# Kernel optimization log

Hardware: AMD Instinct MI355X
Metric: run time of the kernel (lower is better)

The kernel has to match this reference:

```python
"""Hybrid bidirectional encoder trunk: 2 layers of parallel head groups
(short gated convolution mixer + bidirectional multi-scale retention in chunkwise
recurrent form) sharing one combined input projection and one output projection,
followed by a gated ConvFFN channel mixer; pre-RMSNorm, plain residuals, final RMSNorm.

Inputs:  x (BATCH, SEQ, D_MODEL) float32, positions (BATCH, SEQ) int32, parameters.
Output:  (BATCH, SEQ, D_MODEL).
"""
import jax, jax.numpy as jnp
from jax import lax
import numpy as np

D_MODEL = 4096
BATCH = 4
SEQ = 4096
DEPTH = 2

MIX_WIDTH = D_MODEL
CONV_WIDTH = MIX_WIDTH // 2
CONV_GROUPS = 16
RET_WIDTH = MIX_WIDTH - CONV_WIDTH
RET_HEADS = 8
RET_HEAD_DIM = RET_WIDTH // RET_HEADS
CHUNK = 128
SHORT_CONV = 3
D_FF = 256 * ((8 * D_MODEL // 3 + 255) // 256)
ROPE_BASE = 10000.0
EPS = 1e-6
IN_COLS = 3 * CONV_WIDTH + 4 * RET_WIDTH


def rmsnorm(x, g):
    xf = x.astype(jnp.float32)
    y = xf * lax.rsqrt(jnp.mean(xf * xf, axis=-1, keepdims=True) + EPS)
    return (y * g.astype(jnp.float32)).astype(x.dtype)


def dwconv3(x, w, b):
    xp = jnp.pad(x, ((0, 0), (1, 1), (0, 0)))
    return xp[:, :-2] * w[0] + xp[:, 1:-1] * w[1] + xp[:, 2:] * w[2] + b


def rotary(t, cos, sin):
    t1, t2 = jnp.split(t, 2, axis=-1)
    return jnp.concatenate([t1 * cos - t2 * sin, t2 * cos + t1 * sin], axis=-1)


def bidir_retention(q, k, v, log_gamma):
    """Chunkwise-recurrent bidirectional retention.
    o_n = sum_{m<=n} gf^(n-m) q_n.k_m v_m + sum_{m>n} gb^(m-n) q_n.k_m v_m
    q,k,v (B,S,H,D); log_gamma (2,H) float32 (forward, backward). Returns (B,S,H,D)."""
    b, s, h, d = q.shape
    n = s // CHUNK

    def chunks(t):
        return t.reshape(b, n, CHUNK, h, d).transpose(0, 3, 1, 2, 4)

    q, k, v = chunks(q), chunks(k), chunks(v)
    lf = log_gamma[0][:, None]
    lb = log_gamma[1][:, None]
    pos = jnp.arange(CHUNK, dtype=jnp.float32)
    rel = pos[:, None] - pos[None, :]
    dec = jnp.where(rel >= 0,
                    jnp.exp(lf[:, :, None] * jnp.maximum(rel, 0.0)),
                    jnp.exp(lb[:, :, None] * jnp.maximum(-rel, 0.0)))
    scores = jnp.einsum('bhnid,bhnjd->bhnij', q, k) * dec[None, :, None]
    o = jnp.einsum('bhnij,bhnje->bhnie', scores, v)
    wk_f = jnp.exp(lf * (CHUNK - 1 - pos))
    wk_b = jnp.exp(lb * pos)
    kv_f = jnp.einsum('bhncd,bhnce->bhnde', k * wk_f[None, :, None, :, None], v)
    kv_b = jnp.einsum('bhncd,bhnce->bhnde', k * wk_b[None, :, None, :, None], v)
    g_chunk_f = jnp.exp(lf * CHUNK)[None, :, :, None]
    g_chunk_b = jnp.exp(lb * CHUNK)[None, :, :, None]

    def step_f(state, kv):
        return state * g_chunk_f + kv, state

    def step_b(state, kv):
        return state * g_chunk_b + kv, state

    zeros = jnp.zeros(kv_f.shape[:2] + kv_f.shape[3:], kv_f.dtype)
    _, state_f = lax.scan(step_f, zeros, jnp.moveaxis(kv_f, 2, 0))
    _, state_b = lax.scan(step_b, zeros, jnp.moveaxis(kv_b, 2, 0), reverse=True)
    state_f = jnp.moveaxis(state_f, 0, 2)
    state_b = jnp.moveaxis(state_b, 0, 2)
    wq_f = jnp.exp(lf * (pos + 1.0))[None, :, None, :, None]
    wq_b = jnp.exp(lb * (CHUNK - pos))[None, :, None, :, None]
    o = o + wq_f * jnp.einsum('bhnid,bhnde->bhnie', q, state_f) \
          + wq_b * jnp.einsum('bhnid,bhnde->bhnie', q, state_b)
    return o.transpose(0, 2, 3, 1, 4).reshape(b, s, h, d)


def setup_inputs(seed: int = 0) -> dict:
    key = jax.random.key(seed)
    ks = jax.random.split(key, 18)
    f32 = jnp.float32
    nrm = lambda k, shape, scale: jax.random.normal(k, shape, f32) * scale
    base_logit = jnp.asarray(np.log(2.0 ** (5 + np.arange(RET_HEADS)) - 1.0), f32)
    return {
        "x": nrm(ks[0], (BATCH, SEQ, D_MODEL), 1.0),
        "positions": jnp.broadcast_to(jnp.arange(SEQ, dtype=jnp.int32), (BATCH, SEQ)),
        "norm1_g": 1.0 + nrm(ks[1], (DEPTH, D_MODEL), 0.02),
        "w_in": nrm(ks[2], (DEPTH, D_MODEL, IN_COLS), D_MODEL ** -0.5),
        "conv_a_w": nrm(ks[3], (DEPTH, SHORT_CONV, CONV_WIDTH), SHORT_CONV ** -0.5),
        "conv_a_b": nrm(ks[4], (DEPTH, CONV_WIDTH), 0.02),
        "beta_a": 1.0 + nrm(ks[5], (DEPTH, CONV_WIDTH), 0.02),
        "ret_decay_logit": base_logit + nrm(ks[6], (DEPTH, 2, RET_HEADS), 0.05),
        "ret_gn_g": 1.0 + nrm(ks[7], (DEPTH, RET_WIDTH), 0.02),
        "w_out": nrm(ks[8], (DEPTH, MIX_WIDTH, D_MODEL), MIX_WIDTH ** -0.5),
        "norm2_g": 1.0 + nrm(ks[9], (DEPTH, D_MODEL), 0.02),
        "w_gate": nrm(ks[10], (DEPTH, D_MODEL, D_FF), D_MODEL ** -0.5),
        "w_up": nrm(ks[11], (DEPTH, D_MODEL, D_FF), D_MODEL ** -0.5),
        "ffn_conv_w": nrm(ks[12], (DEPTH, SHORT_CONV, D_FF), SHORT_CONV ** -0.5),
        "ffn_conv_b": nrm(ks[13], (DEPTH, D_FF), 0.02),
        "w_down": nrm(ks[14], (DEPTH, D_FF, D_MODEL), D_FF ** -0.5),
        "norm_f_g": 1.0 + nrm(ks[15], (D_MODEL,), 0.02),
    }


def reference(x, positions, norm1_g, w_in, conv_a_w, conv_a_b, beta_a, ret_decay_logit,
              ret_gn_g, w_out, norm2_g, w_gate, w_up, ffn_conv_w, ffn_conv_b, w_down,
              norm_f_g):
    b, s, _ = x.shape
    half = RET_HEAD_DIM // 2
    inv_freq = ROPE_BASE ** (-jnp.arange(half, dtype=jnp.float32) / half)
    ang = positions.astype(jnp.float32)[..., None] * inv_freq
    cos = jnp.cos(ang)[:, :, None, :].astype(x.dtype)
    sin = jnp.sin(ang)[:, :, None, :].astype(x.dtype)
    split_pts = [CONV_WIDTH, 2 * CONV_WIDTH, 3 * CONV_WIDTH,
                 3 * CONV_WIDTH + RET_WIDTH, 3 * CONV_WIDTH + 2 * RET_WIDTH,
                 3 * CONV_WIDTH + 3 * RET_WIDTH]

    for l in range(DEPTH):
        h = rmsnorm(x, norm1_g[l])
        proj = h @ w_in[l]
        a_b, a_c, a_x, r_q, r_k, r_v, r_g = jnp.split(proj, split_pts, axis=-1)
        ya = a_b * dwconv3(a_c * a_x, conv_a_w[l], conv_a_b[l])
        ya = rmsnorm(ya.reshape(b, s, CONV_GROUPS, CONV_WIDTH // CONV_GROUPS),
                     jnp.ones((), jnp.float32)).reshape(b, s, CONV_WIDTH) * beta_a[l]
        q = rotary(r_q.reshape(b, s, RET_HEADS, RET_HEAD_DIM), cos, sin) * (RET_HEAD_DIM ** -0.5)
        k = rotary(r_k.reshape(b, s, RET_HEADS, RET_HEAD_DIM), cos, sin)
        v = r_v.reshape(b, s, RET_HEADS, RET_HEAD_DIM)
        log_gamma = jax.nn.log_sigmoid(ret_decay_logit[l].astype(jnp.float32))
        o = bidir_retention(q, k, v, log_gamma).astype(jnp.float32)
        mu = jnp.mean(o, axis=-1, keepdims=True)
        var = jnp.mean(jnp.square(o - mu), axis=-1, keepdims=True)
        o = ((o - mu) * lax.rsqrt(var + EPS)).reshape(b, s, RET_WIDTH) * ret_gn_g[l]
        yr = o.astype(x.dtype) * jax.nn.silu(r_g)
        y = jnp.concatenate([ya.astype(x.dtype), yr], axis=-1) @ w_out[l]
        x = x + y
        h = rmsnorm(x, norm2_g[l])
        gate = dwconv3(h @ w_gate[l], ffn_conv_w[l], ffn_conv_b[l])
        x = x + (jax.nn.silu(gate) * (h @ w_up[l])) @ w_down[l]

    return rmsnorm(x, norm_f_g)
```

## Files before the change

kernel.hip:

```cpp
#include <hip/hip_runtime.h>
#include <cstdio>
#include <cstdint>

#ifndef PH_MASK
#define PH_MASK 0x3ff
#endif
#define PHON(k) ((PH_MASK >> (k)) & 1)
#ifndef MK_SPLIT
#define MK_SPLIT 0
#endif

namespace pg8 {
#define PG8_LAS __attribute__((address_space(3)))
typedef unsigned short bf16_t;
typedef short bf16x8 __attribute__((ext_vector_type(8)));
typedef float f32x4 __attribute__((ext_vector_type(4)));
typedef unsigned u32x4 __attribute__((ext_vector_type(4)));
constexpr int BM = 256, BK = 64, HALF = 128, HTB = HALF * BK * 2  , STAGE_BYTES = 8 * HTB, NXCD = 8, WGM = 8;

__host__ __device__ __forceinline__ int lds_byte(int r, int c) { const int st = (r >> 4) * 2 + (c >> 5), rr = r & 15, cc = c & 31, ob = rr * 64 + cc * 2; return st * 1024 + (ob ^ (((ob >> 9) & 1) << 5)); }
__host__ __device__ __forceinline__ void stage_rc(int b, int& R, int& C) { const int st = b / 1024, sb = b % 1024, swz = sb ^ (((sb >> 9) & 1) << 5); R = (st >> 1) * 16 + swz / 64; C = (st & 1) * 32 + (swz % 64) / 2; }
__host__ __device__ __forceinline__ int perm32(int rho) { const int n = rho >> 4, i = rho & 15; return 8 * (i >> 2) + 4 * n + (i & 3); }

struct Unit { int pm, pn; };
struct Gemm { const bf16_t* A; const bf16_t* Bt; int M, N, K; };

struct StaticOrder {
    int nM, nN, nwg, G, c;
    __host__ __device__ void init(int M, int N, int G_, int c_) { nM = M / BM; nN = N / BM; nwg = nM * nN; G = G_; c = c_; }
    __host__ __device__ bool next(int i, Unit& u) const {
        const long L = (long)i * G + c; if (L >= nwg) return false;
        int wgid = (int)L; { const int q = nwg / NXCD, r = nwg % NXCD, xcd = wgid % NXCD, off = wgid / NXCD; wgid = (xcd < r ? xcd * (q + 1) : r * (q + 1) + (xcd - r) * q) + off; }
        const int nig = WGM * nN, gid = wgid / nig, fm = gid * WGM, gsz = (nM - fm) < WGM ? (nM - fm) : WGM;
        u.pm = fm + ((wgid % nig) % gsz); u.pn = (wgid % nig) / gsz; return true;
    }
    __device__ __forceinline__ void a_ready(const Unit&) const {}
    __device__ __forceinline__ void done(const Unit&) const {}
};

__device__ __forceinline__ unsigned cvt_pk_bf16(float lo, float hi) { unsigned r; asm volatile("v_cvt_pk_bf16_f32 %0, %1, %2" : "=v"(r) : "v"(lo), "v"(hi)); return r; }
__device__ __forceinline__ u32x4 pack8(const f32x4 a, const f32x4 b) { u32x4 w; w.x = cvt_pk_bf16(a[0], a[1]); w.y = cvt_pk_bf16(a[2], a[3]); w.z = cvt_pk_bf16(b[0], b[1]); w.w = cvt_pk_bf16(b[2], b[3]); return w; }

struct EpiIn {
    static constexpr bool PERM = true, AFTER_DRAIN = false;
    bf16_t* O; int ldc; const float* rstd; const float* cosb; const float* sinb;
    __device__ __forceinline__ void operator()(const f32x4 (&acc)[2][2][4][2], const Unit& u, int wr, int wc, int fr, int fq) const {
        asm volatile("" : "+v"(fr), "+v"(fq));
        const int row0 = u.pm * BM + wr * 64 + fr, col0 = u.pn * BM + wc * 32 + 8 * fq, typ = u.pn >> 3;
        const bool rot = (typ == 3) || (typ == 5); const float osc = (typ == 3) ? 0.0625f : 1.0f;
#pragma unroll
        for (int ai = 0; ai < 2; ++ai)
#pragma unroll
            for (int m = 0; m < 4; ++m) { const int row = row0 + ai * HALF + m * 16; const float rs = rstd[row]; bf16_t* rowp = O + (size_t)row * ldc + col0;
                if (rot) { const float sc = rs * osc; const float* cp = cosb + (size_t)row * 128 + wc * 32 + 8 * fq; const float* sp = sinb + (size_t)row * 128 + wc * 32 + 8 * fq;
                    const f32x4 c0 = *(const f32x4*)cp, c1 = *(const f32x4*)(cp + 4), s0 = *(const f32x4*)sp, s1 = *(const f32x4*)(sp + 4);
                    const f32x4 a0 = acc[ai][0][m][0] * sc, a1 = acc[ai][0][m][1] * sc, b0 = acc[ai][1][m][0] * sc, b1 = acc[ai][1][m][1] * sc;
                    *(u32x4*)(rowp) = pack8(a0 * c0 - b0 * s0, a1 * c1 - b1 * s1);
                    *(u32x4*)(rowp + HALF) = pack8(b0 * c0 + a0 * s0, b1 * c1 + a1 * s1);
                } else {
#pragma unroll
                    for (int bj = 0; bj < 2; ++bj) *(u32x4*)(rowp + bj * HALF) = pack8(acc[ai][bj][m][0] * rs, acc[ai][bj][m][1] * rs);
                } }
    }
};
struct EpiKV {
    static constexpr bool PERM = true, AFTER_DRAIN = false;
    bf16_t* KFT; bf16_t* KBT; bf16_t* VT; int ldc; const float* rstd; const float* cosT; const float* sinT; const float* lgam;
    __device__ __forceinline__ void operator()(const f32x4 (&acc)[2][2][4][2], const Unit& u, int wr, int wc, int fr, int fq) const {
        asm volatile("" : "+v"(fr), "+v"(fq));
        const int tok0 = u.pn * BM + wc * 32 + 8 * fq;
        if (u.pm < 8) {
            const int h = u.pm; const float lf = lgam[h], lb = lgam[8 + h];
#pragma unroll
            for (int bj = 0; bj < 2; ++bj) { const int tok = tok0 + bj * HALF; const f32x4 r0 = *(const f32x4*)(rstd + tok), r1 = *(const f32x4*)(rstd + tok + 4);
                f32x4 wf0, wf1, wb0, wb1; const int cpos = wc * 32 + 8 * fq;
#pragma unroll
                for (int j = 0; j < 4; ++j) { wf0[j] = __expf(lf * (float)(127 - (cpos + j))); wf1[j] = __expf(lf * (float)(127 - (cpos + 4 + j))); wb0[j] = __expf(lb * (float)(cpos + j)); wb1[j] = __expf(lb * (float)(cpos + 4 + j)); }
#pragma unroll
                for (int m = 0; m < 4; ++m) { const int d = wr * 64 + m * 16 + fr;
                    const float* cp = cosT + (size_t)d * ldc + tok; const float* sp = sinT + (size_t)d * ldc + tok;
                    const f32x4 c0 = *(const f32x4*)cp, c1 = *(const f32x4*)(cp + 4), s0 = *(const f32x4*)sp, s1 = *(const f32x4*)(sp + 4);
                    const f32x4 a0 = acc[0][bj][m][0] * r0, a1 = acc[0][bj][m][1] * r1, b0 = acc[1][bj][m][0] * r0, b1 = acc[1][bj][m][1] * r1;
                    const f32x4 o10 = a0 * c0 - b0 * s0, o11 = a1 * c1 - b1 * s1, o20 = b0 * c0 + a0 * s0, o21 = b1 * c1 + a1 * s1;
                    const size_t off1 = (size_t)(h * 256 + d) * ldc + tok, off2 = off1 + (size_t)128 * ldc;
                    *(u32x4*)(KFT + off1) = pack8(o10 * wf0, o11 * wf1); *(u32x4*)(KFT + off2) = pack8(o20 * wf0, o21 * wf1);
                    *(u32x4*)(KBT + off1) = pack8(o10 * wb0, o11 * wb1); *(u32x4*)(KBT + off2) = pack8(o20 * wb0, o21 * wb1); } }
        } else {
            const int rowb = (u.pm - 8) * BM + wr * 64 + fr;
#pragma unroll
            for (int bj = 0; bj < 2; ++bj) { const int tok = tok0 + bj * HALF; const f32x4 r0 = *(const f32x4*)(rstd + tok), r1 = *(const f32x4*)(rstd + tok + 4);
#pragma unroll
                for (int ai = 0; ai < 2; ++ai)
#pragma unroll
                    for (int m = 0; m < 4; ++m) *(u32x4*)(VT + (size_t)(rowb + ai * HALF + m * 16) * ldc + tok) = pack8(acc[ai][bj][m][0] * r0, acc[ai][bj][m][1] * r1); }
        }
    }
};
struct EpiScale {
    static constexpr bool PERM = true, AFTER_DRAIN = false;
    bf16_t* O; int ldc; const float* rstd;
    __device__ __forceinline__ void operator()(const f32x4 (&acc)[2][2][4][2], const Unit& u, int wr, int wc, int fr, int fq) const {
        asm volatile("" : "+v"(fr), "+v"(fq));
        const int row0 = u.pm * BM + wr * 64 + fr, col0 = u.pn * BM + wc * 32 + 8 * fq;
#pragma unroll
        for (int ai = 0; ai < 2; ++ai)
#pragma unroll
            for (int m = 0; m < 4; ++m) { const int row = row0 + ai * HALF + m * 16; const float rs = rstd[row]; bf16_t* rowp = O + (size_t)row * ldc + col0;
#pragma unroll
                for (int bj = 0; bj < 2; ++bj) *(u32x4*)(rowp + bj * HALF) = pack8(acc[ai][bj][m][0] * rs, acc[ai][bj][m][1] * rs); }
    }
};
struct EpiRes {
    static constexpr bool PERM = true, AFTER_DRAIN = false;
    const float* xin; float* xout; bf16_t* xb; float* part; int ldc;
    __device__ __forceinline__ void operator()(const f32x4 (&acc)[2][2][4][2], const Unit& u, int wr, int wc, int fr, int fq) const {
        asm volatile("" : "+v"(fr), "+v"(fq));
        const int row0 = u.pm * BM + wr * 64 + fr, col0 = u.pn * BM + wc * 32 + 8 * fq;
#pragma unroll
        for (int ai = 0; ai < 2; ++ai)
#pragma unroll
            for (int m = 0; m < 4; ++m) { const int row = row0 + ai * HALF + m * 16; const size_t off = (size_t)row * ldc + col0; float ss = 0.f;
#pragma unroll
// ... 349 lines not shown
        for (int m = gw; m < M; m += NGW) { const float* xr = F_x + (size_t)m * D + 8 * F.lane; f32x4 v[16]; float ss = 0.f;
#pragma unroll
            for (int j = 0; j < 8; ++j) { v[2 * j] = *(const f32x4*)(xr + 512 * j); v[2 * j + 1] = *(const f32x4*)(xr + 512 * j + 4); }
#pragma unroll
            for (int j = 0; j < 16; ++j) ss += (v[j].x * v[j].x + v[j].y * v[j].y) + (v[j].z * v[j].z + v[j].w * v[j].w);
            ss = wave_sum(ss); if (F.lane == 0) F_rstd1[m] = 1.0f / sqrtf(ss * (1.0f / D) + EPS);
            bf16* o = F_XB + (size_t)m * D + 8 * F.lane;
#pragma unroll
            for (int j = 0; j < 8; ++j) *(v4u*)(o + 512 * j) = pg8::pack8(v[2 * j], v[2 * j + 1]); }
        { const int gt = gw * 64 + F.lane, NT = NGW * 64; const int j = gt & 127;
          const float inv = exp2f(-(float)j * (13.287712379549449f / 128.0f));
          for (int idx = gt; idx < M * 128; idx += NT) { const int m = idx >> 7; const float ang = (float)F_pos[m] * inv;
              const double a = (double)ang, k = rint(a * 0.15915494309189535), r = a - k * 6.283185307179586; const float rf = (float)r;
              const float c = cosf(rf), s = sinf(rf);
              F_cosb[idx] = c; F_sinb[idx] = s; F_cosT[(size_t)j * M + m] = c; F_sinT[(size_t)j * M + m] = s; } }
        if (blockIdx.x == 0 && F.tid < DEPTH * 2 * RH) { const float xl = F_dlogit[F.tid]; const float t = __expf(-xl);
            const float ser = t * (1.0f - t * (0.5f - t * (0.33333334f - t * (0.25f - t * 0.2f)))); F_lgam[F.tid] = -((t < 0.04f) ? ser : __logf(1.0f + t)); }
    } else rstd_from_part(F, F_rstd1);
}

__device__ __forceinline__ void mixer_a(Frame& F, int l) {
    const int gw = F.vcu * NWAVES + F.wave, NGW = F.G * NWAVES;
    for (int item = gw; item < (M / 32) * 4; item += NGW) {
        const int t0 = (item >> 2) * 32, c0 = (item & 3) * 512 + F.lane * 8;
        float w0[8], w1[8], w2[8], bb[8], be[8];
        { const float* cw = F_conv_a_w + (size_t)l * 3 * CW + c0; const float* cb = F_conv_a_b + (size_t)l * CW + c0; const float* bt = F_beta_a + (size_t)l * CW + c0;
#pragma unroll
          for (int j = 0; j < 8; ++j) { w0[j] = cw[j]; w1[j] = cw[CW + j]; w2[j] = cw[2 * CW + j]; bb[j] = cb[j]; be[j] = bt[j]; } }
        float pp[8], pc[8], pn[8];
        auto prod = [&](int t, float (&p)[8]) { const bf16* r = F_PROJ + (size_t)t * N1 + c0; float a[8], b[8]; unpack8(*(const v4u*)(r + COL_AC), a); unpack8(*(const v4u*)(r + COL_AX), b);
#pragma unroll
            for (int j = 0; j < 8; ++j) p[j] = a[j] * b[j]; };
        if ((t0 & (SEQ - 1)) == 0) {
#pragma unroll
            for (int j = 0; j < 8; ++j) pp[j] = 0.f;
        } else prod(t0 - 1, pp);
        prod(t0, pc);
        for (int t = t0; t < t0 + 32; ++t) {
            if ((t & (SEQ - 1)) == SEQ - 1) {
#pragma unroll
                for (int j = 0; j < 8; ++j) pn[j] = 0.f;
            } else prod(t + 1, pn);
            float ab[8], y[8]; unpack8(*(const v4u*)(F_PROJ + (size_t)t * N1 + COL_AB + c0), ab); float ss = 0.f;
#pragma unroll
            for (int j = 0; j < 8; ++j) { y[j] = ab[j] * (w0[j] * pp[j] + w1[j] * pc[j] + w2[j] * pn[j] + bb[j]); ss += y[j] * y[j]; }
            ss += __shfl_xor(ss, 1); ss += __shfl_xor(ss, 2); ss += __shfl_xor(ss, 4); ss += __shfl_xor(ss, 8);
            const float r = 1.0f / sqrtf(ss * (1.0f / 128.0f) + EPS);
            v4u o; o.x = pk2(y[0] * r * be[0], y[1] * r * be[1]); o.y = pk2(y[2] * r * be[2], y[3] * r * be[3]); o.z = pk2(y[4] * r * be[4], y[5] * r * be[5]); o.w = pk2(y[6] * r * be[6], y[7] * r * be[7]);
            *(v4u*)(F_YCAT + (size_t)t * D + c0) = o;
#pragma unroll
            for (int j = 0; j < 8; ++j) { pp[j] = pc[j]; pc[j] = pn[j]; }
        }
    }
}

#define MFMA32(a, b, c) __builtin_amdgcn_mfma_f32_32x32x16_bf16((a), (b), (c), 0, 0, 0)
__device__ __forceinline__ void scan_phase(Frame& F, int l) {
    const int gw = F.vcu * NWAVES + F.wave, NGW = F.G * NWAVES, li = F.lane & 31, hh = F.lane >> 5;
    for (int unit = gw; unit < BATCH * RH * 2 * 8 * 4; unit += NGW) {
        const int eq = unit & 3, dblk = (unit >> 2) & 7, dir = (unit >> 5) & 1, h = (unit >> 6) & 7, b = unit >> 9;
        const bf16* KT = (dir ? F_KBT : F_KFT) + (size_t)(h * HD + dblk * 32 + li) * M + (size_t)b * SEQ + 8 * hh;
        const bf16* VT = F_VT + (size_t)(h * HD + eq * 64 + li) * M + (size_t)b * SEQ + 8 * hh;
        bf16* ST = (dir ? F_SBT : F_SFT) + ((size_t)(b * RH + h) * NCH * HD + eq * 64 + li) * HD + dblk * 32 + 4 * hh;
        const float g128 = __expf(128.0f * F_lgam[l * 16 + dir * 8 + h]);
        f32x16 s0, s1;
#pragma unroll
        for (int r = 0; r < 16; ++r) { s0[r] = 0.f; s1[r] = 0.f; }
        for (int step = 0; step < NCH; ++step) {
            const int n = dir ? (NCH - 1 - step) : step;
            bf16* st = ST + (size_t)n * HD * HD;
#pragma unroll
            for (int g = 0; g < 4; ++g) { v2u a; a.x = pk2(s0[4 * g], s0[4 * g + 1]); a.y = pk2(s0[4 * g + 2], s0[4 * g + 3]); *(v2u*)(st + 8 * g) = a;
                v2u c; c.x = pk2(s1[4 * g], s1[4 * g + 1]); c.y = pk2(s1[4 * g + 2], s1[4 * g + 3]); *(v2u*)(st + 32 * HD + 8 * g) = c; }
#pragma unroll
            for (int r = 0; r < 16; ++r) { s0[r] *= g128; s1[r] *= g128; }
            const bf16* kt = KT + n * CHUNK; const bf16* vt = VT + n * CHUNK;
#pragma unroll
            for (int ks = 0; ks < 8; ++ks) { const bf16x8 a = *(const bf16x8*)(kt + 16 * ks), b0 = *(const bf16x8*)(vt + 16 * ks), b1 = *(const bf16x8*)(vt + (size_t)32 * M + 16 * ks);
                s0 = MFMA32(a, b0, s0); s1 = MFMA32(a, b1, s1); }
        }
    }
}

__device__ __forceinline__ void intra_phase(Frame& F, int l) {
    LAS float* red1 = (LAS float*)(F.lds + RING_OFF); LAS float* red2 = red1 + 256;
    const int w = F.wave, ib = w & 3, eh = w >> 2, li = F.lane & 31, hh = F.lane >> 5;
    const float L2E = 1.4426950408889634f;
    for (int unit = F.vcu; unit < BATCH * RH * NCH; unit += F.G) {
        const int n = unit & 31, h = (unit >> 5) & 7, b = unit >> 8;
        int i = 32 * ib + li; asm volatile("" : "+v"(i));
        const int tok0 = b * SEQ + n * CHUNK, tok = tok0 + i;
        const float lf = F_lgam[l * 16 + h], lb = F_lgam[l * 16 + 8 + h];
        const bf16* qp = F_PROJ + (size_t)tok * N1 + COL_Q + h * HD + 8 * hh;
#define QF(s) (*(const bf16x8*)(qp + 16 * (s)))
        bf16x8 pf[4][2];
        { const bf16* kp = F_PROJ + (size_t)(tok0 + li) * N1 + COL_K + h * HD + 8 * hh; const float lf2 = lf * L2E, lb2 = lb * L2E;
#pragma unroll
          for (int jt = 0; jt < 4; ++jt) {
              f32x16 sc;
#pragma unroll
              for (int r = 0; r < 16; ++r) sc[r] = 0.f;
#pragma unroll
              for (int s = 0; s < 16; ++s) { const bf16x8 a = *(const bf16x8*)(kp + (size_t)jt * 32 * N1 + 16 * s); sc = MFMA32(a, QF(s), sc); if (s == 7) asm volatile("" ::: "memory"); }
#pragma unroll
              for (int s2 = 0; s2 < 2; ++s2) {
                  float pv[8];
#pragma unroll
                  for (int jj = 0; jj < 8; ++jj) { const int r = 8 * s2 + jj; const int j = 32 * jt + (r & 3) + 8 * (r >> 2) + 4 * hh; const int dd = i - j;
                      const float e = (dd >= 0) ? lf2 * (float)dd : lb2 * (float)(-dd); pv[jj] = sc[r] * exp2f(e); }
                  v4u pw; pw.x = pk2(pv[0], pv[1]); pw.y = pk2(pv[2], pv[3]); pw.z = pk2(pv[4], pv[5]); pw.w = pk2(pv[6], pv[7]);
                  pf[jt][s2] = __builtin_bit_cast(bf16x8, pw); }
              asm volatile("" ::: "memory"); } }
        f32x16 acc[4];
#pragma unroll
        for (int et = 0; et < 4; ++et)
#pragma unroll
            for (int r = 0; r < 16; ++r) acc[et][r] = 0.f;
        const size_t sbase = ((size_t)(b * RH + h) * NCH + n) * HD * HD + (size_t)(128 * eh + li) * HD + 8 * hh;
        { const bf16* sf = F_SFT + sbase;
#pragma unroll
          for (int et = 0; et < 4; ++et) {
#pragma unroll
              for (int s = 0; s < 16; ++s) { const bf16x8 a = *(const bf16x8*)(sf + et * 32 * HD + 16 * s); acc[et] = MFMA32(a, QF(s), acc[et]); if (s == 7) asm volatile("" ::: "memory"); }
              asm volatile("" ::: "memory"); } }
        { const float ratio = __expf(lf * (float)(i + 1) - lb * (float)(CHUNK - i));
#pragma unroll
          for (int et = 0; et < 4; ++et)
#pragma unroll
              for (int r = 0; r < 16; ++r) acc[et][r] *= ratio; }
        { const bf16* sb = F_SBT + sbase;
#pragma unroll
          for (int et = 0; et < 4; ++et) {
#pragma unroll
              for (int s = 0; s < 16; ++s) { const bf16x8 a = *(const bf16x8*)(sb + et * 32 * HD + 16 * s); acc[et] = MFMA32(a, QF(s), acc[et]); if (s == 7) asm volatile("" ::: "memory"); }
              asm volatile("" ::: "memory"); } }
        { const float wb = __expf(lb * (float)(CHUNK - i));
#pragma unroll
          for (int et = 0; et < 4; ++et)
#pragma unroll
              for (int r = 0; r < 16; ++r) acc[et][r] *= wb; }
        { const bf16* vp = F_VT + (size_t)(h * HD + 128 * eh + li) * M + tok0 + 4 * hh;
#pragma unroll
          for (int et = 0; et < 4; ++et) {
#pragma unroll
              for (int jt = 0; jt < 4; ++jt)
#pragma unroll
                  for (int s2 = 0; s2 < 2; ++s2) { const bf16* vq = vp + (size_t)et * 32 * M + 32 * jt + 16 * s2;
                      const v2u lo = *(const v2u*)vq, hi = *(const v2u*)(vq + 8); v4u aw; aw.x = lo.x; aw.y = lo.y; aw.z = hi.x; aw.w = hi.y;
                      acc[et] = MFMA32(__builtin_bit_cast(bf16x8, aw), pf[jt][s2], acc[et]); }
              asm volatile("" ::: "memory"); } }
#undef QF
        float s = 0.f;
#pragma unroll
        for (int et = 0; et < 4; ++et)
#pragma unroll
            for (int r = 0; r < 16; ++r) s += acc[et][r];
        s += __shfl_xor(s, 32);
        if (hh == 0) red1[w * 32 + li] = s;
        LDS_WAIT(); __syncthreads();
        const float mean = (red1[ib * 32 + li] + red1[(ib + 4) * 32 + li]) * (1.0f / HD);
        float q = 0.f;
#pragma unroll
        for (int et = 0; et < 4; ++et)
#pragma unroll
            for (int r = 0; r < 16; ++r) { const float dlt = acc[et][r] - mean; q += dlt * dlt; }
        q += __shfl_xor(q, 32);
        if (hh == 0) red2[w * 32 + li] = q;
        LDS_WAIT(); __syncthreads();
        const float rstd = 1.0f / sqrtf((red2[ib * 32 + li] + red2[(ib + 4) * 32 + li]) * (1.0f / HD) + EPS);
        { const float* gn = F_gn_g + (size_t)l * RW + h * HD; const bf16* gp = F_PROJ + (size_t)tok * N1 + COL_G + h * HD; bf16* yp = F_YCAT + (size_t)tok * D + CW + h * HD;
#pragma unroll
          for (int et = 0; et < 4; ++et)
#pragma unroll
              for (int g = 0; g < 4; ++g) { const int e4 = 128 * eh + 32 * et + 8 * g + 4 * hh; const f32x4 gv = *(const f32x4*)(gn + e4); const v2u gw2 = *(const v2u*)(gp + e4);
                  const float gt[4] = {bflo(gw2.x), bfhi(gw2.x), bflo(gw2.y), bfhi(gw2.y)}; float y[4];
#pragma unroll
                  for (int j = 0; j < 4; ++j) { const float sg = gt[j] / (1.0f + __expf(-gt[j])); y[j] = (acc[et][4 * g + j] - mean) * rstd * gv[j] * sg; }
                  v2u o; o.x = pk2(y[0], y[1]); o.y = pk2(y[2], y[3]); *(v2u*)(yp + e4) = o; } }
    }
}

__device__ __forceinline__ void act_phase(Frame& F, int l) {
    const int gw = F.vcu * NWAVES + F.wave, NGW = F.G * NWAVES;
    for (int item = gw; item < (M / 32) * 22; item += NGW) {
        const int tb = item / 22, cg = item - tb * 22; const int t0 = tb * 32, c0 = cg * 512 + F.lane * 8;
        if (c0 >= FF) continue;
        float w0[8], w1[8], w2[8], bb[8];
        { const float* cw = F_ffn_w + (size_t)l * 3 * FF + c0; const float* cb = F_ffn_b + (size_t)l * FF + c0;
#pragma unroll
          for (int j = 0; j < 8; ++j) { w0[j] = cw[j]; w1[j] = cw[FF + j]; w2[j] = cw[2 * FF + j]; bb[j] = cb[j]; } }
        float gp[8], gc[8], gn[8];
        if ((t0 & (SEQ - 1)) == 0) {
#pragma unroll
            for (int j = 0; j < 8; ++j) gp[j] = 0.f;
        } else unpack8(*(const v4u*)(F_GU + (size_t)(t0 - 1) * NGU + c0), gp);
        unpack8(*(const v4u*)(F_GU + (size_t)t0 * NGU + c0), gc);
        for (int t = t0; t < t0 + 32; ++t) {
            if ((t & (SEQ - 1)) == SEQ - 1) {
#pragma unroll
                for (int j = 0; j < 8; ++j) gn[j] = 0.f;
            } else unpack8(*(const v4u*)(F_GU + (size_t)(t + 1) * NGU + c0), gn);
            float u[8], y[8]; unpack8(*(const v4u*)(F_GU + (size_t)t * NGU + FF + c0), u);
#pragma unroll
            for (int j = 0; j < 8; ++j) { const float z = w0[j] * gp[j] + w1[j] * gc[j] + w2[j] * gn[j] + bb[j]; y[j] = z / (1.0f + __expf(-z)) * u[j]; }
            v4u o; o.x = pk2(y[0], y[1]); o.y = pk2(y[2], y[3]); o.z = pk2(y[4], y[5]); o.w = pk2(y[6], y[7]);
            *(v4u*)(F_ACT + (size_t)t * FF + c0) = o;
#pragma unroll
            for (int j = 0; j < 8; ++j) { gp[j] = gc[j]; gc[j] = gn[j]; }
        }
    }
}

__device__ __forceinline__ void final_phase(Frame& F) {
    const int gw = F.vcu * NWAVES + F.wave, NGW = F.G * NWAVES;
    for (int m = gw; m < M; m += NGW) {
        const float s = wave_sum(F_part[(size_t)m * 64 + F.lane]); const float rs = 1.0f / sqrtf(s * (1.0f / D) + EPS);
        float* xr = F_out + (size_t)m * D + 4 * F.lane; const float* gr = F_norm_f + 4 * F.lane;
#pragma unroll
        for (int j = 0; j < 16; ++j) { const f32x4 v = *(const f32x4*)(xr + 256 * j), g = *(const f32x4*)(gr + 256 * j); *(f32x4*)(xr + 256 * j) = v * rs * g; }
    }
}

constexpr int PH_PER_LAYER = 9, N_PHASES = DEPTH * PH_PER_LAYER + 1;

__global__ void __launch_bounds__(NWAVES * 64, 2) enc_fwd(Args args) {
    extern __shared__ __attribute__((aligned(16))) unsigned char lds[];
    Frame F;
    F.lds = (LAS unsigned char*)lds;
    volatile LAS unsigned* MISC = (volatile LAS unsigned*)(F.lds + MISC_OFF);
    F.tid = threadIdx.x; F.lane = F.tid & 63; F.wave = __builtin_amdgcn_readfirstlane(F.tid >> 6);
    F.G = gridDim.x; { const int bx = blockIdx.x; F.vcu = (F.G % 8 == 0) ? (bx % 8) * (F.G / 8) + bx / 8 : bx; }
    F.ap = (const __attribute__((address_space(4))) Args*)__builtin_amdgcn_kernarg_segment_ptr();
    unsigned char* ws = args.ws;
    for (int u = F.tid; u < (LDS_BYTES - LDSCTL_OFF) / 4; u += NWAVES * 64) ((LAS unsigned*)(F.lds + LDSCTL_OFF))[u] = 0u;
    __syncthreads();
    XcdBarrier bar; bar.bar = (unsigned*)(ws + WS_CTL) + CW_BAR; bar.x = 0; bar.st = nullptr;
#if !MK_SPLIT
    bar = xcd_barrier_post((unsigned*)(ws + WS_CTL) + CW_BAR, MISC + 8);
#define GRID_BAR() xcd_barrier(bar)
#else
#define GRID_BAR() do {} while (0)
#endif
    const int lo = args.ph_lo, hi = args.ph_hi;
#define IN(k) (lo <= (k) && (k) < hi)
#define SEAM(k) do { if (IN(k) && IN((k) + 1)) GRID_BAR(); } while (0)
    using namespace pg8;
    for (int l = 0; l < DEPTH; ++l) {
        const int pb = l * PH_PER_LAYER;
#define LAUNDER() do { F.tid = threadIdx.x; asm volatile("" : "+v"(F.tid), "+s"(F.ap)); F.lane = F.tid & 63; } while (0)
        if (PHON(0) && IN(pb + 0)) { LAUNDER(); p0_phase(F, l); } SEAM(pb + 0);
        if (PHON(1) && IN(pb + 1)) { LAUNDER();
            { Gemm g{F_XB, F_WIN, M, N1, D}; StaticOrder S; S.init(M, N1, F.G, (int)blockIdx.x); EpiIn E{F_PROJ, N1, F_rstd1, F_cosb, F_sinb};
              gemm_phase<EpiIn, StaticOrder, PG8_ALIGN, PG8_SP2>(F.lds + RING_OFF, g, S, E); }
            { Gemm g{F_WIN + (size_t)COL_K * D, F_XB, 2 * RW, M, D}; StaticOrder S; S.init(2 * RW, M, F.G, (int)blockIdx.x); EpiKV E{F_KFT, F_KBT, F_VT, M, F_rstd1, F_cosT, F_sinT, F_lgam + l * 16};
              gemm_phase<EpiKV, StaticOrder, PG8_ALIGN, PG8_SP2>(F.lds + RING_OFF, g, S, E); }
        } SEAM(pb + 1);
        if (PHON(2) && IN(pb + 2)) { LAUNDER(); mixer_a(F, l); scan_phase(F, l); } SEAM(pb + 2);
        if (PHON(3) && IN(pb + 3)) { LAUNDER(); intra_phase(F, l); } SEAM(pb + 3);
        if (PHON(4) && IN(pb + 4)) { LAUNDER(); Gemm g{F_YCAT, F_WOUT, M, D, D}; StaticOrder S; S.init(M, D, F.G, (int)blockIdx.x); EpiRes E{l == 0 ? F_x : F_out, F_out, F_XB, F_part, D};
            gemm_phase<EpiRes, StaticOrder, PG8_ALIGN, PG8_SP2>(F.lds + RING_OFF, g, S, E); } SEAM(pb + 4);
        if (PHON(5) && IN(pb + 5)) { LAUNDER(); rstd_from_part(F, F_rstd2); } SEAM(pb + 5);
        if (PHON(6) && IN(pb + 6)) { LAUNDER(); Gemm g{F_XB, F_WGU, M, NGU, D}; StaticOrder S; S.init(M, NGU, F.G, (int)blockIdx.x); EpiScale E{F_GU, NGU, F_rstd2};
            gemm_phase<EpiScale, StaticOrder, PG8_ALIGN, PG8_SP2>(F.lds + RING_OFF, g, S, E); } SEAM(pb + 6);
        if (PHON(7) && IN(pb + 7)) { LAUNDER(); act_phase(F, l); } SEAM(pb + 7);
        if (PHON(8) && IN(pb + 8)) { LAUNDER(); Gemm g{F_ACT, F_WDN, M, D, FF}; StaticOrder S; S.init(M, D, F.G, (int)blockIdx.x); EpiRes E{F_out, F_out, F_XB, F_part, D};
            gemm_phase<EpiRes, StaticOrder, PG8_ALIGN, PG8_SP2>(F.lds + RING_OFF, g, S, E); } SEAM(pb + 8);
    }
    if (PHON(9) && IN(N_PHASES - 1)) { LAUNDER(); final_phase(F); }
#undef IN
#undef SEAM
}

extern "C" void kernel_launch(void* const* d_in, const int* in_sizes, int n_in, void* d_out, int out_size, void* d_ws, size_t ws_size, hipStream_t stream) {
    static int grid = 0;
    if (grid == 0) {
        if (n_in != 17 || in_sizes[0] != M * D || out_size != M * D || ws_size < WS_END) { fprintf(stderr, "kernel_launch: unexpected shapes (n_in %d, in0 %d, out %d, ws %zu < %zu?)\n", n_in, n_in > 0 ? in_sizes[0] : -1, out_size, ws_size, (size_t)WS_END); grid = -1; return; }
        int dev = 0, cus = 0, per_cu = 0;
        if (hipGetDevice(&dev) != hipSuccess || hipDeviceGetAttribute(&cus, hipDeviceAttributeMultiprocessorCount, dev) != hipSuccess) { grid = -1; return; }
        if (hipFuncSetAttribute((const void*)enc_fwd, hipFuncAttributeMaxDynamicSharedMemorySize, LDS_BYTES) != hipSuccess) { fprintf(stderr, "kernel_launch: hipFuncSetAttribute failed\n"); grid = -1; return; }
        if (hipOccupancyMaxActiveBlocksPerMultiprocessor(&per_cu, (const void*)enc_fwd, NWAVES * 64, LDS_BYTES) != hipSuccess || per_cu < 1) fprintf(stderr, "kernel_launch: occupancy query reports %d\n", per_cu);
        (void)hipGetLastError();
        grid = cus;
    }
    if (grid < 0) return;
    if (hipMemsetAsync((char*)d_ws + WS_CTL, 0, CTL_ZERO_BYTES, stream) != hipSuccess) { fprintf(stderr, "kernel_launch: memset failed\n"); return; }
    Args a{};
    for (int i = 0; i < 17; ++i) a.in[i] = d_in[i];
    a.out = (float*)d_out; a.ws = (unsigned char*)d_ws;
#if MK_SPLIT
    for (int p = 0; p < N_PHASES; ++p) { a.ph_lo = p; a.ph_hi = p + 1; hipLaunchKernelGGL(enc_fwd, dim3(grid), dim3(NWAVES * 64), LDS_BYTES, stream, a); }
#else
    a.ph_lo = 0; a.ph_hi = N_PHASES;
    hipLaunchKernelGGL(enc_fwd, dim3(grid), dim3(NWAVES * 64), LDS_BYTES, stream, a);
#endif
    const hipError_t le = hipPeekAtLastError();
    if (le != hipSuccess) fprintf(stderr, "kernel_launch: launch failed: %s\n", hipGetErrorName(le));
}
```

Baseline: 14.44 ms.

## Stage retention intra-chunk operands through LDS with double-buffered async DMA

The intra-chunk retention phase now copies Q, K, the forward and backward state tiles, and V from global memory into LDS with async global_load_lds transfers. A 12-step double-buffered schedule prefetches the next tile, and the next unit's Q and K, while the MFMAs run on the current one. This replaces direct strided global loads into registers with swizzled LDS reads, and adds block barriers at each step and more LDS use. The diff also adds off-by-default probe macros (PH_REPEAT phase repetition and a PROBE_GEMM gemm variant) for timing experiments.

```diff
diff --git a/kernel.hip b/kernel.hip
--- a/kernel.hip
+++ b/kernel.hip
@@ -6,6 +6,10 @@
 #define PH_MASK 0x3ff
 #endif
 #define PHON(k) ((PH_MASK >> (k)) & 1)
+#ifndef PH_REPEAT
+#define PH_REPEAT 0
+#endif
+#define PHREP(k) (((PH_REPEAT >> (k)) & 1) ? 2 : 1)
 #ifndef MK_SPLIT
 #define MK_SPLIT 0
 #endif
@@ -38,6 +42,12 @@
     __device__ __forceinline__ void done(const Unit&) const {}
 };
 
+#ifndef PROBE_GEMM
+#define PROBE_GEMM 0
+#endif
+struct ProbeOrder : StaticOrder {
+    __host__ __device__ bool next(int i, Unit& u) const { const bool ok = StaticOrder::next(i, u); if (PROBE_GEMM == 2) { u.pm = 0; u.pn = 0; } return ok; }
+};
 __device__ __forceinline__ unsigned cvt_pk_bf16(float lo, float hi) { unsigned r; asm volatile("v_cvt_pk_bf16_f32 %0, %1, %2" : "=v"(r) : "v"(lo), "v"(hi)); return r; }
 __device__ __forceinline__ u32x4 pack8(const f32x4 a, const f32x4 b) { u32x4 w; w.x = cvt_pk_bf16(a[0], a[1]); w.y = cvt_pk_bf16(a[2], a[3]); w.z = cvt_pk_bf16(b[0], b[1]); w.w = cvt_pk_bf16(b[2], b[3]); return w; }
 
@@ -553,73 +563,98 @@
     }
 }
 
+__device__ __forceinline__ void dma16(const char* g, LAS unsigned char* l) { __builtin_amdgcn_global_load_lds((const unsigned*)g, (LAS unsigned*)l, 16, 0, 0); }
+__device__ __forceinline__ void intra_dma(Frame& F, const int kind, const int p, LAS unsigned char* dst, int b, int h, int n, int w, int lane) {
+    const int tok0 = b * SEQ + n * CHUNK;
+    if (kind == 4) {
+        const int r0 = w * 4 + (lane >> 4), c = (lane & 15) ^ (r0 & 15);
+        const char* g0 = (const char*)F_VT + ((size_t)(h * HD) * M + tok0) * 2 + c * 16;
+#pragma unroll
+        for (int q = 0; q < 4; ++q) { const int row = q * 32 + r0, e = 128 * (row >> 6) + 64 * p + (row & 63); dma16(g0 + (size_t)e * M * 2, dst + q * 8192 + w * 1024); }
+    } else {
+        const int r0 = w * 2 + (lane >> 5), c = (lane & 31) ^ (r0 & 15);
+        if (kind == 0 || kind == 1) {
+            const char* g0 = (const char*)F_PROJ + ((size_t)(tok0 + (kind == 1 ? 64 * p : 0) + r0) * N1 + (kind == 0 ? COL_Q : COL_K) + h * HD) * 2 + c * 16;
+#pragma unroll
+            for (int q = 0; q < (kind == 0 ? 8 : 4); ++q) dma16(g0 + (size_t)q * 16 * N1 * 2, dst + q * 8192 + w * 1024);
+        } else {
+            const char* g0 = (const char*)(kind == 2 ? F_SFT : F_SBT) + ((size_t)(b * RH + h) * NCH + n) * HD * HD * 2 + c * 16;
+#pragma unroll
+            for (int q = 0; q < 4; ++q) { const int row = q * 16 + r0, e = 128 * (row >> 5) + 32 * p + (row & 31); dma16(g0 + (size_t)e * HD * 2, dst + q * 8192 + w * 1024); }
+        }
+    }
+}
 __device__ __forceinline__ void intra_phase(Frame& F, int l) {
-    LAS float* red1 = (LAS float*)(F.lds + RING_OFF); LAS float* red2 = red1 + 256;
-    const int w = F.wave, ib = w & 3, eh = w >> 2, li = F.lane & 31, hh = F.lane >> 5;
+    LAS unsigned char* QS = F.lds + RING_OFF; LAS unsigned char* BUF = QS + 65536; LAS float* red1 = (LAS float*)(QS + 131072); LAS float* red2 = red1 + 256;
+    const int w = F.wave, ib = w & 3, eh = w >> 2, li = F.lane & 31, hh = F.lane >> 5, sw = li & 15, yx = hh ^ sw;
     const float L2E = 1.4426950408889634f;
-    for (int unit = F.vcu; unit < BATCH * RH * NCH; unit += F.G) {
+    const int nun = BATCH * RH * NCH;
+    if (F.vcu < nun) { const int u0 = F.vcu; intra_dma(F, 0, 0, QS, u0 >> 8, (u0 >> 5) & 7, u0 & 31, w, F.lane); intra_dma(F, 1, 0, BUF, u0 >> 8, (u0 >> 5) & 7, u0 & 31, w, F.lane); }
+    for (int unit = F.vcu; unit < nun; unit += F.G) {
         const int n = unit & 31, h = (unit >> 5) & 7, b = unit >> 8;
+        const int nxt = unit + F.G; const bool has_next = nxt < nun; const int n2 = nxt & 31, h2 = (nxt >> 5) & 7, b2 = nxt >> 8;
         int i = 32 * ib + li; asm volatile("" : "+v"(i));
         const int tok0 = b * SEQ + n * CHUNK, tok = tok0 + i;
         const float lf = F_lgam[l * 16 + h], lb = F_lgam[l * 16 + 8 + h];
-        const bf16* qp = F_PROJ + (size_t)tok * N1 + COL_Q + h * HD + 8 * hh;
-#define QF(s) (*(const bf16x8*)(qp + 16 * (s)))
+        const float lf2 = lf * L2E, lb2 = lb * L2E;
+        const LAS unsigned char* qrow = QS + (32 * ib + li) * 512;
+#define QF(s) (*(const LAS bf16x8*)(qrow + (((2 * (s)) ^ yx) << 4)))
         bf16x8 pf[4][2];
-        { const bf16* kp = F_PROJ + (size_t)(tok0 + li) * N1 + COL_K + h * HD + 8 * hh; const float lf2 = lf * L2E, lb2 = lb * L2E;
-#pragma unroll
-          for (int jt = 0; jt < 4; ++jt) {
-              f32x16 sc;
-#pragma unroll
-              for (int r = 0; r < 16; ++r) sc[r] = 0.f;
-#pragma unroll
-              for (int s = 0; s < 16; ++s) { const bf16x8 a = *(const bf16x8*)(kp + (size_t)jt * 32 * N1 + 16 * s); sc = MFMA32(a, QF(s), sc); if (s == 7) asm volatile("" ::: "memory"); }
-#pragma unroll
-              for (int s2 = 0; s2 < 2; ++s2) {
-                  float pv[8];
-#pragma unroll
-                  for (int jj = 0; jj < 8; ++jj) { const int r = 8 * s2 + jj; const int j = 32 * jt + (r & 3) + 8 * (r >> 2) + 4 * hh; const int dd = i - j;
-                      const float e = (dd >= 0) ? lf2 * (float)dd : lb2 * (float)(-dd); pv[jj] = sc[r] * exp2f(e); }
-                  v4u pw; pw.x = pk2(pv[0], pv[1]); pw.y = pk2(pv[2], pv[3]); pw.z = pk2(pv[4], pv[5]); pw.w = pk2(pv[6], pv[7]);
-                  pf[jt][s2] = __builtin_bit_cast(bf16x8, pw); }
-              asm volatile("" ::: "memory"); } }
         f32x16 acc[4];
 #pragma unroll
         for (int et = 0; et < 4; ++et)
 #pragma unroll
             for (int r = 0; r < 16; ++r) acc[et][r] = 0.f;
-        const size_t sbase = ((size_t)(b * RH + h) * NCH + n) * HD * HD + (size_t)(128 * eh + li) * HD + 8 * hh;
-        { const bf16* sf = F_SFT + sbase;
-#pragma unroll
-          for (int et = 0; et < 4; ++et) {
-#pragma unroll
-              for (int s = 0; s < 16; ++s) { const bf16x8 a = *(const bf16x8*)(sf + et * 32 * HD + 16 * s); acc[et] = MFMA32(a, QF(s), acc[et]); if (s == 7) asm volatile("" ::: "memory"); }
-              asm volatile("" ::: "memory"); } }
-        { const float ratio = __expf(lf * (float)(i + 1) - lb * (float)(CHUNK - i));
-#pragma unroll
-          for (int et = 0; et < 4; ++et)
-#pragma unroll
-              for (int r = 0; r < 16; ++r) acc[et][r] *= ratio; }
-        { const bf16* sb = F_SBT + sbase;
-#pragma unroll
-          for (int et = 0; et < 4; ++et) {
-#pragma unroll
-              for (int s = 0; s < 16; ++s) { const bf16x8 a = *(const bf16x8*)(sb + et * 32 * HD + 16 * s); acc[et] = MFMA32(a, QF(s), acc[et]); if (s == 7) asm volatile("" ::: "memory"); }
-              asm volatile("" ::: "memory"); } }
-        { const float wb = __expf(lb * (float)(CHUNK - i));
-#pragma unroll
-          for (int et = 0; et < 4; ++et)
-#pragma unroll
-              for (int r = 0; r < 16; ++r) acc[et][r] *= wb; }
-        { const bf16* vp = F_VT + (size_t)(h * HD + 128 * eh + li) * M + tok0 + 4 * hh;
-#pragma unroll
-          for (int et = 0; et < 4; ++et) {
-#pragma unroll
-              for (int jt = 0; jt < 4; ++jt)
-#pragma unroll
-                  for (int s2 = 0; s2 < 2; ++s2) { const bf16* vq = vp + (size_t)et * 32 * M + 32 * jt + 16 * s2;
-                      const v2u lo = *(const v2u*)vq, hi = *(const v2u*)(vq + 8); v4u aw; aw.x = lo.x; aw.y = lo.y; aw.z = hi.x; aw.w = hi.y;
-                      acc[et] = MFMA32(__builtin_bit_cast(bf16x8, aw), pf[jt][s2], acc[et]); }
-              asm volatile("" ::: "memory"); } }
+#pragma unroll
+        for (int t = 0; t < 12; ++t) {
+            VM_WAIT(); __syncthreads();
+            LAS unsigned char* nb = BUF + ((t + 1) & 1) * 32768; const LAS unsigned char* cb = BUF + (t & 1) * 32768;
+            int ln = F.lane; asm volatile("" : "+v"(ln));
+            if (t < 11) { const int t1 = t + 1; intra_dma(F, t1 < 2 ? 1 : (t1 < 6 ? 2 : (t1 < 10 ? 3 : 4)), t1 < 2 ? t1 : (t1 < 6 ? t1 - 2 : (t1 < 10 ? t1 - 6 : t1 - 10)), nb, b, h, n, w, ln); }
+            else if (has_next) intra_dma(F, 1, 0, nb, b2, h2, n2, w, ln);
+            if (t == 10 && has_next) intra_dma(F, 0, 0, QS, b2, h2, n2, w, ln);
+            if (t < 2) {
+#pragma unroll
+                for (int jtl = 0; jtl < 2; ++jtl) { const int jt = 2 * t + jtl; const LAS unsigned char* krow = cb + (32 * jtl + li) * 512;
+                    f32x16 sc;
+#pragma unroll
+                    for (int r = 0; r < 16; ++r) sc[r] = 0.f;
+#pragma unroll
+                    for (int s = 0; s < 16; ++s) { const bf16x8 a = *(const LAS bf16x8*)(krow + (((2 * s) ^ yx) << 4)); sc = MFMA32(a, QF(s), sc); }
+#pragma unroll
+                    for (int s2 = 0; s2 < 2; ++s2) {
+                        float pv[8];
+#pragma unroll
+                        for (int jj = 0; jj < 8; ++jj) { const int r = 8 * s2 + jj; const int j = 32 * jt + (r & 3) + 8 * (r >> 2) + 4 * hh; const int dd = i - j;
+                            const float e = (dd >= 0) ? lf2 * (float)dd : lb2 * (float)(-dd); pv[jj] = sc[r] * exp2f(e); }
+                        v4u pw; pw.x = pk2(pv[0], pv[1]); pw.y = pk2(pv[2], pv[3]); pw.z = pk2(pv[4], pv[5]); pw.w = pk2(pv[6], pv[7]);
+                        pf[jt][s2] = __builtin_bit_cast(bf16x8, pw); } }
+            } else if (t < 10) {
+                const int et = (t - 2) & 3; const LAS unsigned char* srow = cb + (32 * eh + li) * 512;
+#pragma unroll
+                for (int s = 0; s < 16; ++s) { const bf16x8 a = *(const LAS bf16x8*)(srow + (((2 * s) ^ yx) << 4)); acc[et] = MFMA32(a, QF(s), acc[et]); }
+                if (t == 5) { const float ratio = __expf(lf * (float)(i + 1) - lb * (float)(CHUNK - i));
+#pragma unroll
+                    for (int e2 = 0; e2 < 4; ++e2)
+#pragma unroll
+                        for (int r = 0; r < 16; ++r) acc[e2][r] *= ratio; }
+                if (t == 9) { const float wb = __expf(lb * (float)(CHUNK - i));
+#pragma unroll
+                    for (int e2 = 0; e2 < 4; ++e2)
+#pragma unroll
+                        for (int r = 0; r < 16; ++r) acc[e2][r] *= wb; }
+            } else {
+                const int p = t - 10;
+#pragma unroll
+                for (int etl = 0; etl < 2; ++etl) { const int et = 2 * p + etl; const LAS unsigned char* vrow = cb + (64 * eh + 32 * etl + li) * 256 + 8 * hh;
+#pragma unroll
+                    for (int jt = 0; jt < 4; ++jt)
+#pragma unroll
+                        for (int s2 = 0; s2 < 2; ++s2) { const v2u lo = *(const LAS v2u*)(vrow + (((4 * jt + 2 * s2) ^ sw) << 4)), hi = *(const LAS v2u*)(vrow + (((4 * jt + 2 * s2 + 1) ^ sw) << 4));
+                            v4u aw; aw.x = lo.x; aw.y = lo.y; aw.z = hi.x; aw.w = hi.y;
+                            acc[et] = MFMA32(__builtin_bit_cast(bf16x8, aw), pf[jt][s2], acc[et]); } }
+            }
+        }
 #undef QF
         float s = 0.f;
 #pragma unroll
@@ -649,6 +684,7 @@
                   for (int j = 0; j < 4; ++j) { const float sg = gt[j] / (1.0f + __expf(-gt[j])); y[j] = (acc[et][4 * g + j] - mean) * rstd * gv[j] * sg; }
                   v2u o; o.x = pk2(y[0], y[1]); o.y = pk2(y[2], y[3]); *(v2u*)(yp + e4) = o; } }
     }
+    VM_WAIT(); __syncthreads();
 }
 
 __device__ __forceinline__ void act_phase(Frame& F, int l) {
@@ -719,21 +755,25 @@
     for (int l = 0; l < DEPTH; ++l) {
         const int pb = l * PH_PER_LAYER;
 #define LAUNDER() do { F.tid = threadIdx.x; asm volatile("" : "+v"(F.tid), "+s"(F.ap)); F.lane = F.tid & 63; } while (0)
-        if (PHON(0) && IN(pb + 0)) { LAUNDER(); p0_phase(F, l); } SEAM(pb + 0);
+        if (PHON(0) && IN(pb + 0)) { for (int rp = 0; rp < PHREP(0); ++rp) { LAUNDER(); p0_phase(F, l); } } SEAM(pb + 0);
         if (PHON(1) && IN(pb + 1)) { LAUNDER();
             { Gemm g{F_XB, F_WIN, M, N1, D}; StaticOrder S; S.init(M, N1, F.G, (int)blockIdx.x); EpiIn E{F_PROJ, N1, F_rstd1, F_cosb, F_sinb};
               gemm_phase<EpiIn, StaticOrder, PG8_ALIGN, PG8_SP2>(F.lds + RING_OFF, g, S, E); }
             { Gemm g{F_WIN + (size_t)COL_K * D, F_XB, 2 * RW, M, D}; StaticOrder S; S.init(2 * RW, M, F.G, (int)blockIdx.x); EpiKV E{F_KFT, F_KBT, F_VT, M, F_rstd1, F_cosT, F_sinT, F_lgam + l * 16};
               gemm_phase<EpiKV, StaticOrder, PG8_ALIGN, PG8_SP2>(F.lds + RING_OFF, g, S, E); }
         } SEAM(pb + 1);
-        if (PHON(2) && IN(pb + 2)) { LAUNDER(); mixer_a(F, l); scan_phase(F, l); } SEAM(pb + 2);
-        if (PHON(3) && IN(pb + 3)) { LAUNDER(); intra_phase(F, l); } SEAM(pb + 3);
+        if (PHON(2) && IN(pb + 2)) { for (int rp = 0; rp < PHREP(2); ++rp) { LAUNDER(); mixer_a(F, l); scan_phase(F, l); } } SEAM(pb + 2);
+        if (PHON(3) && IN(pb + 3)) { for (int rp = 0; rp < PHREP(3); ++rp) { LAUNDER(); intra_phase(F, l); } } SEAM(pb + 3);
         if (PHON(4) && IN(pb + 4)) { LAUNDER(); Gemm g{F_YCAT, F_WOUT, M, D, D}; StaticOrder S; S.init(M, D, F.G, (int)blockIdx.x); EpiRes E{l == 0 ? F_x : F_out, F_out, F_XB, F_part, D};
             gemm_phase<EpiRes, StaticOrder, PG8_ALIGN, PG8_SP2>(F.lds + RING_OFF, g, S, E); } SEAM(pb + 4);
-        if (PHON(5) && IN(pb + 5)) { LAUNDER(); rstd_from_part(F, F_rstd2); } SEAM(pb + 5);
+        if (PHON(5) && IN(pb + 5)) { for (int rp = 0; rp < PHREP(5); ++rp) { LAUNDER(); rstd_from_part(F, F_rstd2); } } SEAM(pb + 5);
         if (PHON(6) && IN(pb + 6)) { LAUNDER(); Gemm g{F_XB, F_WGU, M, NGU, D}; StaticOrder S; S.init(M, NGU, F.G, (int)blockIdx.x); EpiScale E{F_GU, NGU, F_rstd2};
             gemm_phase<EpiScale, StaticOrder, PG8_ALIGN, PG8_SP2>(F.lds + RING_OFF, g, S, E); } SEAM(pb + 6);
-        if (PHON(7) && IN(pb + 7)) { LAUNDER(); act_phase(F, l); } SEAM(pb + 7);
+#if PROBE_GEMM
+        if (IN(pb + 6)) { GRID_BAR(); LAUNDER(); Gemm g{F_XB, F_WGU, M, FF, D}; ProbeOrder S; S.init(M, FF, F.G, (int)blockIdx.x); EpiScale E{F_ACT, FF, F_rstd2};
+            gemm_phase<EpiScale, ProbeOrder, PG8_ALIGN, PG8_SP2>(F.lds + RING_OFF, g, S, E); GRID_BAR(); }
+#endif
+        if (PHON(7) && IN(pb + 7)) { for (int rp = 0; rp < PHREP(7); ++rp) { LAUNDER(); act_phase(F, l); } } SEAM(pb + 7);
         if (PHON(8) && IN(pb + 8)) { LAUNDER(); Gemm g{F_ACT, F_WDN, M, D, FF}; StaticOrder S; S.init(M, D, F.G, (int)blockIdx.x); EpiRes E{F_out, F_out, F_XB, F_part, D};
             gemm_phase<EpiRes, StaticOrder, PG8_ALIGN, PG8_SP2>(F.lds + RING_OFF, g, S, E); } SEAM(pb + 8);
     }
```

Measured after the change: 13.89 ms. -3.8%, faster.
